# Performance work log

Hardware: AMD Instinct MI355X
Metric: run time of the kernel (lower is better)

## Reference

```python
"""Hybrid bidirectional encoder layer (Hymba-style parallel head groups): a short gated centred convolution group and a bidirectional RWKV-7 time-mixing group share one combined input projection and one output projection. Each layer uses DeepNorm post-normalisation.

Inputs:  x_prompt (BATCH, SEQ, D_MODEL), x_sample (DEC_BATCH, DEC_SEQ, D_MODEL), then the shared weights.
Outputs: (y_prompt (BATCH, SEQ, D_MODEL), y_sample (DEC_BATCH, DEC_SEQ, D_MODEL)).
"""
import jax, jax.numpy as jnp
from jax import lax

D_MODEL = 1024
BATCH = 8
SEQ = 2048
DEPTH = 1
DEC_BATCH = 2
DEC_SEQ = 16384

EXPAND = 2
D_MIX = EXPAND * D_MODEL
D_CONV = D_MIX // 2
D_RWKV = D_MIX - D_CONV
HEAD_DIM = 64
N_HEADS = D_RWKV // HEAD_DIM
CONV_WIDTH = 3
R_DECAY = 64
R_ICLR = 64
N_DIRS = 2
N_CONV_IN = 4 * D_CONV
N_RWKV_IN = 4 * D_RWKV + N_DIRS * R_DECAY + N_DIRS * R_ICLR
N_IN = N_CONV_IN + N_RWKV_IN
LN_EPS = 1e-5
LNX_EPS = 64e-5
DN_ALPHA = (2.0 * DEPTH) ** 0.25
DN_BETA = (8.0 * DEPTH) ** -0.25


def layer_norm(x, g, b, eps=LN_EPS):
    xf = x.astype(jnp.float32)
    mu = jnp.mean(xf, -1, keepdims=True)
    var = jnp.mean(jnp.square(xf - mu), -1, keepdims=True)
    return ((xf - mu) * lax.rsqrt(var + eps) * g.astype(jnp.float32) + b.astype(jnp.float32)).astype(x.dtype)


def shift_prev(u):
    return jnp.pad(u, ((0, 0), (1, 0), (0, 0)))[:, :-1]


def shift_next(u):
    return jnp.pad(u, ((0, 0), (0, 1), (0, 0)))[:, 1:]


def short_conv_branch(u, conv_w, conv_b):
    h, bg, cg, z = jnp.split(u, 4, axis=-1)
    p = cg * h
    q = conv_w[0] * shift_prev(p) + conv_w[1] * p + conv_w[2] * shift_next(p) + conv_b
    return bg * q * jax.nn.silu(z)


def rwkv7_scan(r, w, k, v, kk, a):
    xs = tuple(jnp.moveaxis(t, 2, 0) for t in (r, w, k, v, kk, a))
    d, b, _, h, n = r.shape

    def step(S, inp):
        r_t, w_t, k_t, v_t, kk_t, a_t = inp
        sa = jnp.einsum('dbhvk,dbhk->dbhv', S, kk_t)
        S = (S * w_t[..., None, :]
             - sa[..., :, None] * (kk_t * a_t)[..., None, :]
             + v_t[..., :, None] * k_t[..., None, :])
        return S, jnp.einsum('dbhvk,dbhk->dbhv', S, r_t)

    S0 = jnp.zeros((d, b, h, n, n), jnp.float32)
    _, ys = lax.scan(step, S0, xs)
    return jnp.moveaxis(ys, 0, 2)


def rwkv7_branch(u, mu, w0, w_up, a0, a_up, k_k, k_a, r_k, lnx_g, lnx_b):
    out_dtype = u.dtype
    u = u.astype(jnp.float32)
    B, T, _ = u.shape
    c = 0.5 * (shift_prev(u) + shift_next(u))
    m = u + mu.astype(jnp.float32) * (c - u)
    r, k, v, z, lw, la = jnp.split(
        m, [D_RWKV, 2 * D_RWKV, 3 * D_RWKV, 4 * D_RWKV, 4 * D_RWKV + N_DIRS * R_DECAY], axis=-1)
    lw = lw.reshape(B, T, N_DIRS, R_DECAY)
    la = la.reshape(B, T, N_DIRS, R_ICLR)
    wlog = -jax.nn.softplus(-(w0.astype(jnp.float32)
                              + jnp.einsum('btdr,drc->btdc', jnp.tanh(lw), w_up.astype(jnp.float32)))) - 0.5
    decay = jnp.exp(-jnp.exp(wlog))
    a = jax.nn.sigmoid(a0.astype(jnp.float32) + jnp.einsum('btdr,drc->btdc', la, a_up.astype(jnp.float32)))
    kk = (k * k_k.astype(jnp.float32)).reshape(B, T, N_HEADS, HEAD_DIM)
    kk = kk / jnp.maximum(jnp.sqrt(jnp.sum(kk * kk, -1, keepdims=True)), 1e-12)
    kd = k[:, :, None, :] * (1.0 + (a - 1.0) * k_a.astype(jnp.float32))

    def dir_stack(t):
        t = jnp.moveaxis(t, 2, 0).reshape(N_DIRS, B, T, N_HEADS, HEAD_DIM)
        return jnp.stack([t[0], t[1, :, ::-1]])

    def shared(t):
        return jnp.broadcast_to(t.reshape(B, T, 1, -1), (B, T, N_DIRS, t.shape[-1] if t.ndim == 3 else -1))

    kk_flat = kk.reshape(B, T, D_RWKV)
    ys = rwkv7_scan(dir_stack(shared(r)), dir_stack(decay), dir_stack(kd),
                    dir_stack(shared(v)), dir_stack(shared(kk_flat)), dir_stack(a))
    y = ys[0] + ys[1, :, ::-1]
    mean = jnp.mean(y, -1, keepdims=True)
    var = jnp.mean(jnp.square(y - mean), -1, keepdims=True)
    yn = (y - mean) * lax.rsqrt(var + LNX_EPS)
    yn = yn * lnx_g.astype(jnp.float32).reshape(N_HEADS, HEAD_DIM) + lnx_b.astype(jnp.float32).reshape(N_HEADS, HEAD_DIM)
    rh = r.reshape(B, T, N_HEADS, HEAD_DIM)
    kbar = (0.5 * (kd[:, :, 0] + kd[:, :, 1])).reshape(B, T, N_HEADS, HEAD_DIM)
    vh = v.reshape(B, T, N_HEADS, HEAD_DIM)
    bonus = jnp.sum(rh * kbar * r_k.astype(jnp.float32), -1, keepdims=True) * vh
    out = (yn + bonus).reshape(B, T, D_RWKV) * jax.nn.silu(z)
    return out.astype(out_dtype)


def encoder_layer(x, w_in, conv_w, conv_b, shift_mu, w0, w_up, a0, a_up, k_k, k_a, r_k,
                  lnx_g, lnx_b, w_out, ln_g, ln_b):
    u = jnp.einsum('btd,dn->btn', x, w_in)
    y_conv = short_conv_branch(u[..., :N_CONV_IN], conv_w, conv_b)
    y_rwkv = rwkv7_branch(u[..., N_CONV_IN:], shift_mu, w0, w_up, a0, a_up, k_k, k_a, r_k, lnx_g, lnx_b)
    y = jnp.einsum('btm,md->btd', jnp.concatenate([y_conv, y_rwkv], -1), w_out)
    return layer_norm(DN_ALPHA * x + y, ln_g, ln_b)


def trunk(x, emb_ln_g, emb_ln_b, w_in, conv_w, conv_b, shift_mu, w0, w_up, a0, a_up, k_k, k_a, r_k,
          lnx_g, lnx_b, w_out, ln_g, ln_b):
    x = layer_norm(x, emb_ln_g, emb_ln_b)
    for l in range(DEPTH):
        x = encoder_layer(x, w_in[l], conv_w[l], conv_b[l], shift_mu[l], w0[l], w_up[l], a0[l], a_up[l],
                          k_k[l], k_a[l], r_k[l], lnx_g[l], lnx_b[l], w_out[l], ln_g[l], ln_b[l])
    return x


def setup_inputs(seed: int = 0) -> dict:
    key = jax.random.key(seed)
    ks = jax.random.split(key, 20)
    nrm = jax.random.normal
    L = DEPTH
    f32 = jnp.float32
    return {
        "x_prompt": nrm(ks[0], (BATCH, SEQ, D_MODEL), f32),
        "x_sample": nrm(ks[1], (DEC_BATCH, DEC_SEQ, D_MODEL), f32),
        "emb_ln_g": 1.0 + 0.02 * nrm(ks[2], (D_MODEL,), f32),
        "emb_ln_b": 0.02 * nrm(ks[3], (D_MODEL,), f32),
        "w_in": nrm(ks[4], (L, D_MODEL, N_IN), f32) * D_MODEL ** -0.5,
        "conv_w": nrm(ks[5], (L, CONV_WIDTH, D_CONV), f32) * CONV_WIDTH ** -0.5,
        "conv_b": 0.02 * nrm(ks[6], (L, D_CONV), f32),
        "shift_mu": jax.random.uniform(ks[7], (L, N_RWKV_IN), f32, 0.0, 1.0),
        "w0": jax.random.uniform(ks[8], (L, N_DIRS, D_RWKV), f32, -6.5, -1.5),
        "w_up": nrm(ks[9], (L, N_DIRS, R_DECAY, D_RWKV), f32) * 0.1 * R_DECAY ** -0.5,
        "a0": 0.1 * nrm(ks[10], (L, N_DIRS, D_RWKV), f32),
        "a_up": nrm(ks[11], (L, N_DIRS, R_ICLR, D_RWKV), f32) * R_ICLR ** -0.5,
        "k_k": 0.85 + 0.02 * nrm(ks[12], (L, D_RWKV), f32),
        "k_a": 1.0 + 0.02 * nrm(ks[13], (L, D_RWKV), f32),
        "r_k": 0.1 * nrm(ks[14], (L, N_HEADS, HEAD_DIM), f32),
        "lnx_g": 1.0 + 0.02 * nrm(ks[15], (L, D_RWKV), f32),
        "lnx_b": 0.02 * nrm(ks[16], (L, D_RWKV), f32),
        "w_out": nrm(ks[17], (L, D_MIX, D_MODEL), f32) * (D_MIX ** -0.5) * DN_BETA,
        "ln_g": 1.0 + 0.02 * nrm(ks[18], (L, D_MODEL), f32),
        "ln_b": 0.02 * nrm(ks[19], (L, D_MODEL), f32),
    }


def reference(x_prompt, x_sample, emb_ln_g, emb_ln_b, w_in, conv_w, conv_b, shift_mu, w0, w_up, a0, a_up,
              k_k, k_a, r_k, lnx_g, lnx_b, w_out, ln_g, ln_b):
    y_prompt = trunk(x_prompt, emb_ln_g, emb_ln_b, w_in, conv_w, conv_b, shift_mu, w0, w_up, a0, a_up,
                     k_k, k_a, r_k, lnx_g, lnx_b, w_out, ln_g, ln_b)
    y_sample = trunk(x_sample, emb_ln_g, emb_ln_b, w_in, conv_w, conv_b, shift_mu, w0, w_up, a0, a_up,
                     k_k, k_a, r_k, lnx_g, lnx_b, w_out, ln_g, ln_b)
    return (y_prompt, y_sample)
```

## Files before the change

kernel.hip:

```cpp
#include <hip/hip_runtime.h>
#include <hip/hip_cooperative_groups.h>
#include <cstdio>
#include <cstdint>
namespace cg = cooperative_groups;
namespace pg8 {
#define PG8_LAS __attribute__((address_space(3)))
typedef unsigned short bf16_t;
typedef short bf16x8 __attribute__((ext_vector_type(8)));
typedef float f32x4 __attribute__((ext_vector_type(4)));
typedef unsigned u32x4 __attribute__((ext_vector_type(4)));
constexpr int BM = 256, BK = 64, HALF = 128, HTB = HALF * BK * 2  , STAGE_BYTES = 8 * HTB, NXCD = 8, WGM = 4;

__host__ __device__ __forceinline__ int lds_byte(int r, int c) { const int st = (r >> 4) * 2 + (c >> 5), rr = r & 15, cc = c & 31, ob = rr * 64 + cc * 2; return st * 1024 + (ob ^ (((ob >> 9) & 1) << 5)); }
__host__ __device__ __forceinline__ void stage_rc(int b, int& R, int& C) { const int st = b / 1024, sb = b % 1024, swz = sb ^ (((sb >> 9) & 1) << 5); R = (st >> 1) * 16 + swz / 64; C = (st & 1) * 32 + (swz % 64) / 2; }
__host__ __device__ __forceinline__ int perm32(int rho) { const int n = rho >> 4, i = rho & 15; return 8 * (i >> 2) + 4 * n + (i & 3); }

struct Unit { int pm, pn; };
struct Gemm { const bf16_t* A; const bf16_t* Bt; int M, N, K; };

struct StaticOrder {
    int nM, nN, nwg, G, c;
    __host__ __device__ void init(int M, int N, int G_, int c_) { nM = M / BM; nN = N / BM; nwg = nM * nN; G = G_; c = c_; }
    __host__ __device__ bool next(int i, Unit& u) const {
        const long L = (long)i * G + c; if (L >= nwg) return false;
// ... 162 lines not shown
typedef float f32x2e __attribute__((ext_vector_type(2)));
__device__ __forceinline__ unsigned cvtpk_(float lo, float hi) { f32x2e v = {lo, hi}; bf16x2e_t b = __builtin_convertvector(v, bf16x2e_t); return __builtin_bit_cast(unsigned, b); }
__device__ __forceinline__ float shx(float v, int lane, int o) { return __int_as_float(__builtin_amdgcn_ds_bpermute((lane ^ o) << 2, __float_as_int(v))); }
__device__ __forceinline__ float wsum(float v, int lane) {
#pragma unroll
    for (int o = 32; o; o >>= 1) v += shx(v, lane, o);
    return v;
}
__device__ __forceinline__ float sigmoidf_(float x) { return 1.f / (1.f + __expf(-x)); }
__device__ __forceinline__ float siluf_(float x) { return x * sigmoidf_(x); }
__device__ __forceinline__ float rl(float v, int l) { return __int_as_float(__builtin_amdgcn_readlane(__float_as_int(v), l)); }

__device__ __forceinline__ void slab_info(int s, int& tok0, int& nseq, int& T) { if (s == 0) { tok0 = 0; nseq = 8; T = 2048; } else { tok0 = SLAB * s; nseq = 1; T = 16384; } }
__device__ __forceinline__ const float* slab_x(KP p, int s) { return s == 0 ? p->in[I_XP] : p->in[I_XS] + (size_t)(s - 1) * SLAB * D; }

__device__ __forceinline__ int orig_col(int jv) {
    if (jv >= 4096) return jv;
    const int pn = jv >> 8, bj = (jv >> 7) & 1, wc = (jv >> 5) & 3, fq = (jv >> 3) & 3, n = (jv >> 2) & 1, j = jv & 3;
    return (2 * bj + n) * 1024 + 64 * pn + 16 * wc + 4 * fq + j;
}

__device__ void phase_weights(KP p, int wid0) {
    KP_FRESH(p);
    int gt = blockIdx.x * 512 + hw_tid(wid0); asm volatile("" : "+v"(gt)); const int nt = gridDim.x * 512;
    bf16_t* win = (bf16_t*)(p->ws + WS_WIN); bf16_t* wout = (bf16_t*)(p->ws + WS_WOUT);
    const float* w_in = p->in[I_WIN]; const float* w_out = p->in[I_WOUT];
    for (int idx = gt; idx < NIN * 128; idx += nt) {
        const int jv = idx % NIN, kg = idx / NIN, oc = orig_col(jv);
        float v[8];
#pragma unroll
        for (int i = 0; i < 8; ++i) v[i] = w_in[(size_t)(kg * 8 + i) * NIN + oc];
        u32x4 w; w.x = pk2(v[0], v[1]); w.y = pk2(v[2], v[3]); w.z = pk2(v[4], v[5]); w.w = pk2(v[6], v[7]);
        *(u32x4*)(win + (size_t)jv * D + kg * 8) = w;
    }
    for (int idx = gt; idx < D * 256; idx += nt) {
        const int n = idx % D, kg = idx / D;
        float v[8];
#pragma unroll
        for (int i = 0; i < 8; ++i) v[i] = w_out[(size_t)(kg * 8 + i) * D + n];
        u32x4 w; w.x = pk2(v[0], v[1]); w.y = pk2(v[2], v[3]); w.z = pk2(v[4], v[5]); w.w = pk2(v[6], v[7]);
        *(u32x4*)(wout + (size_t)n * 2048 + kg * 8) = w;
    }
}

__device__ __forceinline__ bf16_t* xn_buf(KP p, int s) { return s == 1 ? (bf16_t*)(p->out + (size_t)2 * SLAB * D) : (bf16_t*)(p->ws + WS_XN); }
__device__ __forceinline__ void phase_ln(KP p, int s, int wid0, int wg0) {
    KP_FRESH(p);
    int tid_ = hw_tid(wid0); asm volatile("" : "+v"(tid_)); int lane = tid_ & 63; const int gw = ((int)blockIdx.x - wg0) * 8 + (tid_ >> 6), nw = ((int)gridDim.x - wg0) * 8;
    const float* x = slab_x(p, s); bf16_t* xn = xn_buf(p, s); float* stats = (float*)(p->ws + WS_STATS) + (size_t)s * SLAB * 2;
    const float4* g4 = (const float4*)p->in[I_EG]; const float4* b4 = (const float4*)p->in[I_EB];
    for (int gi = gw; gi < SLAB / 4; gi += nw) {
        const int r0 = gi * 4;
        asm volatile("" : "+v"(lane));
        float4 v[4][4];
#pragma unroll
        for (int k = 0; k < 4; ++k)
#pragma unroll
            for (int i = 0; i < 4; ++i) v[k][i] = ((const float4*)(x + (size_t)(r0 + k) * D))[lane + 64 * i];
#pragma unroll
        for (int k = 0; k < 4; ++k) {
            const int r = r0 + k;
            float sum = 0.f;
#pragma unroll
            for (int i = 0; i < 4; ++i) sum += v[k][i].x + v[k][i].y + v[k][i].z + v[k][i].w;
            const float mean = wsum(sum, lane) * (1.f / 1024.f);
            float sq = 0.f;
#pragma unroll
            for (int i = 0; i < 4; ++i) { float a = v[k][i].x - mean, b = v[k][i].y - mean, c = v[k][i].z - mean, d = v[k][i].w - mean; sq += a * a + b * b + c * c + d * d; }
            const float rstd = rsqrtf(wsum(sq, lane) * (1.f / 1024.f) + 1e-5f);
            if (lane == 0) { stats[r * 2] = mean; stats[r * 2 + 1] = rstd; }
#pragma unroll
            for (int i = 0; i < 4; ++i) {
                const float4 g = g4[lane + 64 * i], b = b4[lane + 64 * i];
                u32x2 w; w.x = cvtpk_((v[k][i].x - mean) * rstd * g.x + b.x, (v[k][i].y - mean) * rstd * g.y + b.y);
                w.y = cvtpk_((v[k][i].z - mean) * rstd * g.z + b.z, (v[k][i].w - mean) * rstd * g.w + b.w);
                *(u32x2*)(xn + (size_t)r * D + (lane + 64 * i) * 4) = w;
            }
        }
    }
}

struct EpiU {
    static constexpr bool PERM = true, AFTER_DRAIN = false;
    bf16_t* U; bf16_t* TMP;
    __device__ __forceinline__ void operator()(const f32x4 (&acc)[2][2][4][2], const pg8::Unit& u, int wr, int wc, int fr, int fq) const {
        const int row0 = u.pm * 256 + wr * 64 + fr;
        if (u.pn < 16) {
            const int ch0 = 64 * u.pn + 16 * wc + 4 * fq;
#pragma unroll
            for (int ai = 0; ai < 2; ++ai)
#pragma unroll
                for (int m = 0; m < 4; ++m) {
                    bf16_t* rowp = U + (size_t)(row0 + ai * 128 + m * 16) * UW + ch0;
                    const f32x4 h = acc[ai][0][m][0], B = acc[ai][0][m][1], C = acc[ai][1][m][0], z = acc[ai][1][m][1];
                    float pp[4], gg[4];
#pragma unroll
                    for (int j = 0; j < 4; ++j) { pp[j] = C[j] * h[j]; gg[j] = B[j] * siluf_(z[j]); }
                    u32x2 w0; w0.x = pk2(pp[0], pp[1]); w0.y = pk2(pp[2], pp[3]);
                    u32x2 w1; w1.x = pk2(gg[0], gg[1]); w1.y = pk2(gg[2], gg[3]);
                    *(u32x2*)rowp = w0; *(u32x2*)(rowp + 1024) = w1;
                }
        } else {
            const int col0 = 256 * (u.pn - 16) + 32 * wc + 8 * fq; const bool zt = (u.pn >= 28) && (u.pn < 32);
#pragma unroll
            for (int ai = 0; ai < 2; ++ai)
#pragma unroll
                for (int m = 0; m < 4; ++m) {
                    bf16_t* rowp = zt ? U + (size_t)(row0 + ai * 128 + m * 16) * UW + URW + col0 : TMP + (size_t)(row0 + ai * 128 + m * 16) * 4352 + col0;
#pragma unroll
                    for (int bj = 0; bj < 2; ++bj) {
                        const f32x4 v0 = acc[ai][bj][m][0], v1 = acc[ai][bj][m][1];
                        u32x4 w; w.x = pk2(v0[0], v0[1]); w.y = pk2(v0[2], v0[3]); w.z = pk2(v1[0], v1[1]); w.w = pk2(v1[2], v1[3]);
                        *(u32x4*)(rowp + bj * 128) = w;
                    }
                }
        }
    }
};

struct EpiOut {
    static constexpr bool PERM = true, AFTER_DRAIN = false;
    float* out; const float* x; const float* stats; const float* eg; const float* eb;
    __device__ __forceinline__ void operator()(const f32x4 (&acc)[2][2][4][2], const pg8::Unit& u, int wr, int wc, int fr, int fq) const {
        const int row0 = u.pm * 256 + wr * 64 + fr, col0 = u.pn * 256 + wc * 32 + 8 * fq;
#pragma unroll
        for (int ai = 0; ai < 2; ++ai)
#pragma unroll
            for (int m = 0; m < 4; ++m) {
                const int row = row0 + ai * 128 + m * 16;
                const float mean = stats[row * 2], rstd = stats[row * 2 + 1];
#pragma unroll
                for (int bj = 0; bj < 2; ++bj)
#pragma unroll
                    for (int n = 0; n < 2; ++n) {
                        const int c = col0 + bj * 128 + 4 * n;
                        const float4 xv = *(const float4*)(x + (size_t)row * D + c), g = *(const float4*)(eg + c), b = *(const float4*)(eb + c);
                        const f32x4 a = acc[ai][bj][m][n];
                        float4 o;
                        o.x = DN_ALPHA * ((xv.x - mean) * rstd * g.x + b.x) + a[0]; o.y = DN_ALPHA * ((xv.y - mean) * rstd * g.y + b.y) + a[1];
                        o.z = DN_ALPHA * ((xv.z - mean) * rstd * g.z + b.z) + a[2]; o.w = DN_ALPHA * ((xv.w - mean) * rstd * g.w + b.w) + a[3];
                        *(float4*)(out + (size_t)row * D + c) = o;
                    }
            }
    }
};

typedef short bf16x8 __attribute__((ext_vector_type(8)));
typedef short s16x4 __attribute__((ext_vector_type(4)));
typedef __bf16 bf16x2_t __attribute__((ext_vector_type(2)));
typedef float f32x2 __attribute__((ext_vector_type(2)));
#define MFMA16(a, b, c) __builtin_amdgcn_mfma_f32_16x16x32_bf16((a), (b), (c), 0, 0, 0)
#define DI __device__ __forceinline__
constexpr int IMG_STRIDE = 144;
constexpr int WG_FRAG = 0;
constexpr int WG_CONST = 16384;
constexpr int WV_BASE = 16384 + 2560;
constexpr int WV_BYTES = 3 * 16 * IMG_STRIDE + 256;
static_assert(WV_BASE + 8 * WV_BYTES <= LDS_BYTES, "scan LDS map");

DI unsigned cvtpk(float lo, float hi) { f32x2 v = {lo, hi}; bf16x2_t b = __builtin_convertvector(v, bf16x2_t); return __builtin_bit_cast(unsigned, b); }
DI bf16x8 mkfrag(unsigned a, unsigned b, unsigned c, unsigned d) { u32x4 w = {a, b, c, d}; return __builtin_bit_cast(bf16x8, w); }
DI bf16x8 frag_f4(f32x4 a, f32x4 b) { return mkfrag(cvtpk(a[0], a[1]), cvtpk(a[2], a[3]), cvtpk(b[0], b[1]), cvtpk(b[2], b[3])); }
DI float bperm(float v, int srclane) { return __int_as_float(__builtin_amdgcn_ds_bpermute(srclane << 2, __float_as_int(v))); }
DI float lo16(unsigned w) { return __uint_as_float(w << 16); }
DI float hi16(unsigned w) { return __uint_as_float(w & 0xffff0000u); }
template <int CTRL> DI float dpp0(float x) { return __int_as_float(__builtin_amdgcn_update_dpp(0, __float_as_int(x), CTRL, 0xf, 0xf, true)); }
template <int CTRL> DI float dpp1(float x) { return __int_as_float(__builtin_amdgcn_update_dpp(0x3f800000, __float_as_int(x), CTRL, 0xf, 0xf, false)); }
DI float fsig(float x) { return __builtin_amdgcn_rcpf(1.f + __expf(-x)); }
DI f32x4 ld4(const bf16_t* ur) { const u32x2 c = *(const u32x2*)ur; return (f32x4){lo16(c.x), hi16(c.x), lo16(c.y), hi16(c.y)}; }

DI void split_frag(f32x4 a, f32x4 b, bf16x8& hi, bf16x8& lo) {
    f32x4 ah, bh;
    unsigned w[4] = {cvtpk(a[0], a[1]), cvtpk(a[2], a[3]), cvtpk(b[0], b[1]), cvtpk(b[2], b[3])};
    ah[0] = lo16(w[0]); ah[1] = hi16(w[0]); ah[2] = lo16(w[1]); ah[3] = hi16(w[1]); bh[0] = lo16(w[2]); bh[1] = hi16(w[2]); bh[2] = lo16(w[3]); bh[3] = hi16(w[3]);
    hi = mkfrag(w[0], w[1], w[2], w[3]); lo = frag_f4(a - ah, b - bh);
}
struct ChunkIn { u32x2 k[4], r[4], v[4]; bf16x8 tl[2], la[2]; };
template <int PASS> DI void chunk_load(ChunkIn& c, const bf16_t* ur, int h, int d, int q) {
#pragma unroll
    for (int n = 0; n < 4; ++n) {
        c.k[n] = *(const u32x2*)(ur + 1024 + h * 64 + 16 * n + 4 * q);
        if (PASS == 2) { c.v[n] = *(const u32x2*)(ur + 2048 + h * 64 + 16 * n + 4 * q); c.r[n] = *(const u32x2*)(ur + h * 64 + 16 * n + 4 * q); }
    }
#pragma unroll
    for (int ks = 0; ks < 2; ++ks) { const bf16_t* ul = ur + 4096 + d * 64 + 32 * ks + 8 * q; c.tl[ks] = *(const bf16x8*)ul; c.la[ks] = *(const bf16x8*)(ul + 128); }
}
DI f32x4 up4(u32x2 c) { return (f32x4){lo16(c.x), hi16(c.x), lo16(c.y), hi16(c.y)}; }
template <int PASS>
__device__ void phase_scan(KP p, int s, unsigned char* ldsg, int wid0) {
    KP_FRESH(p);
    const int wid = wid0;
    int tok0, nseq, T; slab_info(s, tok0, nseq, T);
    const int LS = 256, lgseg = (s == 0) ? 3 : 6, nseg = 1 << lgseg, nblk = (nseq * 32 << lgseg) >> 3;
    const bf16_t* U = (const bf16_t*)(p->ws + WS_U);
    bf16_t* YS = (bf16_t*)(p->ws + WS_YS); float* BON = (float*)(p->ws + WS_BON);
    float* PQ = (float*)(p->ws + WS_PQ); const float* SST = (const float*)(p->ws + WS_SST);
    float* cst = (float*)(ldsg + WG_CONST);
    const int wo = WV_BASE + wid * WV_BYTES;
// ... 258 lines not shown
            CR_PUT(ra, g);
            if (g + 14 < nsteps) CR_ISSUE(ra, g + 14);
            if (g + 7 < nsteps) CR_PUT(rb, g + 7);
        }
#undef CR_ISSUE
#undef CR_PUT
    } else {
        f32x4 S[4];
#pragma unroll
        for (int mt = 0; mt < 4; ++mt) S[mt] = (f32x4){0.f, 0.f, 0.f, 0.f};
        for (int g = 0; g < nseg; ++g) {
            const size_t item = (size_t)chain * nseg + g;
#pragma unroll
            for (int mt = 0; mt < 4; ++mt) *(f32x4*)(SST + item * 4096 + ((mt * 4 + nt) * 64 + lane) * 4) = S[mt];
            if (g == nsteps) break;
            const int slot = g % CR_SLOTS; const unsigned gen = 2u * (unsigned)(g / CR_SLOTS); unsigned sp = 0;
            while (flags[slot] != gen + 1u && ++sp < (1u << 20)) __builtin_amdgcn_s_sleep(1);
            bf16x8 ah[4][2]; f32x4 qv[4];
#pragma unroll
            for (int mt = 0; mt < 4; ++mt) {
                qv[mt] = *(const f32x4*)(ldsg + slot * CR_SLOT_BYTES + (8 + mt) * 1024 + lane * 16);
#pragma unroll
                for (int ks = 0; ks < 2; ++ks) ah[mt][ks] = *(const bf16x8*)(ldsg + slot * CR_SLOT_BYTES + (mt * 2 + ks) * 1024 + lane * 16);
            }
            asm volatile("s_waitcnt lgkmcnt(0)" ::: "memory"); __builtin_amdgcn_wave_barrier();
            if (lane == 0) flags[slot] = gen + 2u;
            bf16x8 bh[2], bl[2];
            split_frag(S[0], S[1], bh[0], bl[0]); split_frag(S[2], S[3], bh[1], bl[1]);
#pragma unroll
            for (int mt = 0; mt < 4; ++mt) {
                f32x4 acc = qv[mt];
#pragma unroll
                for (int ks = 0; ks < 2; ++ks) { acc = MFMA16(ah[mt][ks], bh[ks], acc); acc = MFMA16(ah[mt][ks], bl[ks], acc); }
                S[mt] = acc;
            }
        }
    }
}

__device__ void phase_combine(KP p, int s, int wid0) {
    KP_FRESH(p);
    int tid_ = hw_tid(wid0); asm volatile("" : "+v"(tid_));
    const int lane = tid_ & 63, wid = tid_ >> 6, fr = lane & 15, q = lane >> 4;
    int tok0, nseq, T; slab_info(s, tok0, nseq, T);
    const int lgseg = (s == 0) ? 3 : 6, nseg = 1 << lgseg, nwork = nseq * 32 * 4;
    const float* PQ = (const float*)(p->ws + WS_PQ); float* SST = (float*)(p->ws + WS_SST);
    for (int wk = blockIdx.x * 8 + wid; wk < nwork; wk += gridDim.x * 8) {
        const int nt = wk & 3, chain = wk >> 2;
        f32x4 S[4];
#pragma unroll
        for (int mt = 0; mt < 4; ++mt) S[mt] = (f32x4){0.f, 0.f, 0.f, 0.f};
        struct CStep { bf16x8 ah[4][2]; f32x4 q[4]; };
#define CMB_LOAD(c, gg) do { const int g_ = (gg) < nseg - 1 ? (gg) : nseg - 2; const unsigned char* b_ = (const unsigned char*)(PQ + ((size_t)chain * nseg + g_) * 8192); \
        _Pragma("unroll") for (int mt = 0; mt < 4; ++mt) { (c).q[mt] = *(const f32x4*)(b_ + 16384 + ((mt * 4 + nt) * 64 + lane) * 16); \
            _Pragma("unroll") for (int ks = 0; ks < 2; ++ks) (c).ah[mt][ks] = *(const bf16x8*)(b_ + (((mt * 2 + ks) * 2 + 0) * 64 + lane) * 16); } } while (0)
        CStep c0, c1, c2;
        CMB_LOAD(c0, 0); CMB_LOAD(c1, 1); CMB_LOAD(c2, 2);
        for (int g = 0; g < nseg; ++g) {
            const size_t item = (size_t)chain * nseg + g;
#pragma unroll
            for (int mt = 0; mt < 4; ++mt) *(f32x4*)(SST + item * 4096 + ((mt * 4 + nt) * 64 + lane) * 4) = S[mt];
            if (g == nseg - 1) break;
            const CStep cc = c0; c0 = c1; c1 = c2;
            CMB_LOAD(c2, g + 3);
            bf16x8 bh[2], bl[2];
            split_frag(S[0], S[1], bh[0], bl[0]); split_frag(S[2], S[3], bh[1], bl[1]);
#pragma unroll
            for (int mt = 0; mt < 4; ++mt) {
                f32x4 acc = cc.q[mt];
#pragma unroll
                for (int ks = 0; ks < 2; ++ks) { acc = MFMA16(cc.ah[mt][ks], bh[ks], acc); acc = MFMA16(cc.ah[mt][ks], bl[ks], acc); }
                S[mt] = acc;
            }
        }
#undef CMB_LOAD
    }
}

DI void unpack8(u32x4 w, float (&f)[8]) { f[0] = lo16(w.x); f[1] = hi16(w.x); f[2] = lo16(w.y); f[3] = hi16(w.y); f[4] = lo16(w.z); f[5] = hi16(w.z); f[6] = lo16(w.w); f[7] = hi16(w.w); }
__device__ void phase_shift(KP p, int s, int wid0) {
    KP_FRESH(p);
    int tid_ = hw_tid(wid0); asm volatile("" : "+v"(tid_));
    int tok0, nseq, T; slab_info(s, tok0, nseq, T);
    const bf16_t* TMP = (const bf16_t*)(p->ws + WS_TMP); bf16_t* U = (bf16_t*)(p->ws + WS_U);
    const float* mu = p->in[I_MU];
    const int gt = blockIdx.x * 512 + tid_, nt = gridDim.x * 512;
    for (int unit = gt; unit < 416 * (SLAB / 16); unit += nt) {
        const int cg0 = unit % 416, cg = cg0 < 384 ? cg0 : cg0 + 128, rb = unit / 416, c0 = cg * 8, r0 = rb * 16;
        const bool tanh_cols = (c0 >= 4096) && (c0 < 4096 + 128);
        float m[8];
        { const f32x4 a = *(const f32x4*)(mu + c0), b = *(const f32x4*)(mu + c0 + 4); m[0] = a[0]; m[1] = a[1]; m[2] = a[2]; m[3] = a[3]; m[4] = b[0]; m[5] = b[1]; m[6] = b[2]; m[7] = b[3]; }
        const bf16_t* src = TMP + (size_t)r0 * 4352 + c0; bf16_t* dst = U + (size_t)r0 * UW + URW + c0;
        const int t0 = r0 & (T - 1);
        u32x4 raw[18];
        raw[0] = (t0 > 0) ? *(const u32x4*)(src - 4352) : (u32x4){0u, 0u, 0u, 0u};
#pragma unroll
        for (int i = 0; i < 16; ++i) raw[i + 1] = *(const u32x4*)(src + (size_t)i * 4352);
        raw[17] = (t0 + 16 < T) ? *(const u32x4*)(src + (size_t)16 * 4352) : (u32x4){0u, 0u, 0u, 0u};
        float prev[8], cur[8], nxt[8];
        unpack8(raw[0], prev); unpack8(raw[1], cur);
#pragma unroll
        for (int i = 0; i < 16; ++i) {
            unpack8(raw[i + 2], nxt);
            float o[8];
#pragma unroll
            for (int e = 0; e < 8; ++e) {
                float v = cur[e] + m[e] * (0.5f * (prev[e] + nxt[e]) - cur[e]);
                if (tanh_cols) v = 1.f - 2.f * __builtin_amdgcn_rcpf(1.f + __expf(2.f * v));
                o[e] = v; prev[e] = cur[e]; cur[e] = nxt[e];
            }
            *(u32x4*)(dst + (size_t)i * UW) = (u32x4){cvtpk(o[0], o[1]), cvtpk(o[2], o[3]), cvtpk(o[4], o[5]), cvtpk(o[6], o[7])};
        }
    }
}

__device__ void phase_post(KP p, int s, int wid0) {
    KP_FRESH(p);
    int tid_ = hw_tid(wid0); asm volatile("" : "+v"(tid_));
    const int lane = tid_ & 63, gw = blockIdx.x * 8 + (tid_ >> 6), nw = gridDim.x * 8;
    int tok0, nseq, T; slab_info(s, tok0, nseq, T);
    const bf16_t* U = (const bf16_t*)(p->ws + WS_U);
    const bf16_t* YS = (const bf16_t*)(p->ws + WS_YS); const float* BON = (const float*)(p->ws + WS_BON);
    bf16_t* ymix = (bf16_t*)(p->ws + WS_YMIX);
    for (int unit = gw; unit < (SLAB / 16) * 2; unit += nw) {
        const int half = unit & 1, r0 = (unit >> 1) * 16, c0 = half * 512 + lane * 8, h = c0 >> 6;
        float cw0[8], cw1[8], cw2[8], cbv[8], lg[8], lb[8];
        {
            const float* cw = p->in[I_CW]; const float* cb = p->in[I_CB]; const float* g = p->in[I_LXG]; const float* b = p->in[I_LXB];
#pragma unroll
            for (int e = 0; e < 8; ++e) { cw0[e] = cw[c0 + e]; cw1[e] = cw[1024 + c0 + e]; cw2[e] = cw[2048 + c0 + e]; cbv[e] = cb[c0 + e]; lg[e] = g[c0 + e]; lb[e] = b[c0 + e]; }
        }
        const int t0 = r0 & (T - 1);
        const bf16_t* up = U + (size_t)r0 * UW + c0;
        float pprev[8], pcur[8], pnxt[8], zprev[8], zcur[8], znxt[8], muz[8];
        if (t0 > 0) { unpack8(*(const u32x4*)(up - UW), pprev); unpack8(*(const u32x4*)(up - UW + URW + 3072), zprev); } else { for (int e = 0; e < 8; ++e) { pprev[e] = 0.f; zprev[e] = 0.f; } }
        unpack8(*(const u32x4*)up, pcur); unpack8(*(const u32x4*)(up + URW + 3072), zcur);
        { const float* mu = p->in[I_MU];
#pragma unroll
          for (int e = 0; e < 8; ++e) muz[e] = mu[3072 + c0 + e]; }
        for (int ib = 0; ib < 16; ib += 4) {
            u32x4 rp[4], rg[4], rv[4], rz[4], ry0[4], ry1[4]; float bonv[4];
#pragma unroll
            for (int r = 0; r < 4; ++r) {
                const int i = ib + r, row = r0 + i;
                const bf16_t* ur = up + (size_t)i * UW;
                rp[r] = (t0 + i < T - 1) ? *(const u32x4*)(ur + UW) : (u32x4){0u, 0u, 0u, 0u};
                rz[r] = (t0 + i < T - 1) ? *(const u32x4*)(ur + UW + URW + 3072) : (u32x4){0u, 0u, 0u, 0u};
                rg[r] = *(const u32x4*)(ur + 1024); rv[r] = *(const u32x4*)(ur + URW + 2048);
                ry0[r] = *(const u32x4*)(YS + (size_t)row * DR + c0); ry1[r] = *(const u32x4*)(YS + ((size_t)SLAB + row) * DR + c0);
                bonv[r] = BON[(size_t)row * 16 + h] + BON[((size_t)SLAB + row) * 16 + h];
            }
#pragma unroll
            for (int r = 0; r < 4; ++r) {
                const int row = r0 + ib + r;
                float gg[8], vv[8], zz[8], y[8], y1[8];
                unpack8(rp[r], pnxt); unpack8(rg[r], gg); unpack8(rv[r], vv); unpack8(rz[r], znxt); unpack8(ry0[r], y); unpack8(ry1[r], y1);
#pragma unroll
                for (int e = 0; e < 8; ++e) { zz[e] = zcur[e] + muz[e] * (0.5f * (zprev[e] + znxt[e]) - zcur[e]); zprev[e] = zcur[e]; zcur[e] = znxt[e]; }
                const float bon = bonv[r];
#pragma unroll
                for (int e = 0; e < 8; ++e) y[e] += y1[e];
                float sum = 0.f;
#pragma unroll
                for (int e = 0; e < 8; ++e) sum += y[e];
                sum += shx(sum, lane, 1); sum += shx(sum, lane, 2); sum += shx(sum, lane, 4);
                const float mean = sum * (1.f / 64.f);
                float sq = 0.f;
#pragma unroll
                for (int e = 0; e < 8; ++e) { const float dl = y[e] - mean; sq += dl * dl; }
                sq += shx(sq, lane, 1); sq += shx(sq, lane, 2); sq += shx(sq, lane, 4);
                const float rstd = rsqrtf(sq * (1.f / 64.f) + 64e-5f);
                float oc[8], orw[8];
#pragma unroll
                for (int e = 0; e < 8; ++e) {
                    oc[e] = gg[e] * (cw0[e] * pprev[e] + cw1[e] * pcur[e] + cw2[e] * pnxt[e] + cbv[e]);
                    orw[e] = ((y[e] - mean) * rstd * lg[e] + lb[e] + bon * vv[e]) * (zz[e] * fsig(zz[e]));
                    pprev[e] = pcur[e]; pcur[e] = pnxt[e];
                }
                *(u32x4*)(ymix + (size_t)row * 2048 + c0) = (u32x4){cvtpk(oc[0], oc[1]), cvtpk(oc[2], oc[3]), cvtpk(oc[4], oc[5]), cvtpk(oc[6], oc[7])};
                *(u32x4*)(ymix + (size_t)row * 2048 + 1024 + c0) = (u32x4){cvtpk(orw[0], orw[1]), cvtpk(orw[2], orw[3]), cvtpk(orw[4], orw[5]), cvtpk(orw[6], orw[7])};
            }
        }
    }
}

__device__ void phase_lnout(KP p, int s, int wid0) {
    KP_FRESH(p);
    int tid_ = hw_tid(wid0); asm volatile("" : "+v"(tid_)); int lane = tid_ & 63; const int gw = blockIdx.x * 8 + (tid_ >> 6), nw = gridDim.x * 8;
    float* out = p->out + (size_t)s * SLAB * D;
    const float4* g4 = (const float4*)p->in[I_LG]; const float4* b4 = (const float4*)p->in[I_LB];
    for (int r0 = gw; r0 < SLAB; r0 += 4 * nw) {
        asm volatile("" : "+v"(lane));
        float4 v[4][4];
#pragma unroll
        for (int k = 0; k < 4; ++k)
// ... 48 lines not shown
}
__device__ __forceinline__ void xcd_barrier_complete(unsigned* bar, unsigned x, unsigned& nloc, unsigned& nx) {
    const unsigned G = gridDim.x * gridDim.y * gridDim.z;
    unsigned sum, cnt, mine, sp = 0u;
    for (;;) {
        sum = 0u; cnt = 0u; mine = 0u;
#pragma unroll
        for (unsigned j = 0; j < 16; ++j) { const unsigned c = xb_ld(&bar[XB_XCNT(j)]); sum += c; cnt += (c > 0u) ? 1u : 0u; mine = (j == x) ? c : mine; }
        if (sum == G) break;
        __builtin_amdgcn_s_sleep(1);
        if ((++sp & 255u) == 0u) { if (xb_ld(&bar[XB_TMO])) break; if (sp > XB_SPIN_CAP) { atomicAdd(&bar[XB_TMO], 1u); break; } }
    }
    nloc = mine > 0u ? mine : 1u; nx = cnt > 0u ? cnt : 1u;
}

__device__ __forceinline__ void xcd_barrier(const XcdBarrier& b) {
    asm volatile("s_waitcnt vmcnt(0)" ::: "memory");
    __syncthreads();
    if (threadIdx.x == 0) {
        unsigned* bar = b.bar;
        __builtin_amdgcn_s_waitcnt(0);
        unsigned nloc = b.st[0], nx = b.st[1];
        if (nloc == 0u) { xcd_barrier_complete(bar, b.x, nloc, nx); b.st[0] = nloc; b.st[1] = nx; }
        const unsigned old = xb_add(&bar[XB_XSUB(b.x)], 1u);
        const unsigned gen = old / nloc;
        if (old + 1u == (gen + 1u) * nloc) {
            __builtin_amdgcn_fence(__ATOMIC_RELEASE, "agent");
            asm volatile("s_waitcnt vmcnt(0)" ::: "memory");
            const unsigned og = xb_add(&bar[XB_TOP], 1u);
            const unsigned tg = og / nx;
            if (og + 1u == (tg + 1u) * nx) xb_add(&bar[XB_TOPGEN], 1u);
            else XB_SPIN(xb_ld(&bar[XB_TOPGEN]) == tg, bar);
            __builtin_amdgcn_fence(__ATOMIC_ACQUIRE, "agent");
            xb_add(&bar[XB_XGEN(b.x)], 1u);
            asm volatile("s_waitcnt vmcnt(0)" ::: "memory");
        } else {
            XB_SPIN(xb_ld(&bar[XB_XGEN(b.x)]) == gen, bar);
            __builtin_amdgcn_fence(__ATOMIC_ACQUIRE, "agent");
            asm volatile("s_waitcnt vmcnt(0)" ::: "memory");
        }
    }
    __syncthreads();
}

#ifndef REP_SHIFT
#define REP_SHIFT 1
#endif
#ifndef REP_G2
#define REP_G2 1
#endif
#ifndef REP_SCAN
#define REP_SCAN 1
#endif
#ifndef REP_POST
#define REP_POST 1
#endif
#ifndef REP_G1
#define REP_G1 1
#endif
#define GBAR() xcd_barrier(bar)
__global__ void __launch_bounds__(512, 2) fwd_megakernel(Params p_unused) {
    extern __shared__ __attribute__((aligned(16))) unsigned char lds_raw[];
    PG8_LAS unsigned char* lds = (PG8_LAS unsigned char*)lds_raw;
    cg::grid_group grid = cg::this_grid();
    KP p = (KP)__builtin_amdgcn_kernarg_segment_ptr();
    if (threadIdx.x < 2) ((volatile LAS unsigned*)(lds + LDS_BYTES - 64))[threadIdx.x] = 0u;
    __syncthreads();
    {
        unsigned* bw = (unsigned*)(((const Params __attribute__((address_space(4)))*)__builtin_amdgcn_kernarg_segment_ptr())->ws + WS_BAR);
        if (blockIdx.x == 0) { for (int w = threadIdx.x; w < XCD_BAR_WORDS; w += 512) __hip_atomic_store(bw + w, 0u, __ATOMIC_RELAXED, __HIP_MEMORY_SCOPE_AGENT); __threadfence(); }
        grid.sync();
    }
    XcdBarrier bar = xcd_barrier_post((unsigned*)(((const Params __attribute__((address_space(4)))*)__builtin_amdgcn_kernarg_segment_ptr())->ws + WS_BAR), (volatile LAS unsigned*)(lds + LDS_BYTES - 64));
    const int wid0 = __builtin_amdgcn_readfirstlane((int)threadIdx.x >> 6);
    phase_weights(p, wid0);
    for (int s = -1; s < 3; ++s) {
        if (s == 0) GBAR();
        if (s >= 0)
        for (int rep = 0; rep < REP_G1; ++rep) {
            if (rep) GBAR();
            KP_FRESH(p);
            pg8::Gemm g; g.A = xn_buf(p, s); g.Bt = (const bf16_t*)(p->ws + WS_WIN); g.M = SLAB; g.N = NIN; g.K = D;
            pg8::StaticOrder S; S.init(g.M, g.N, gridDim.x, blockIdx.x);
            EpiU E; E.U = (bf16_t*)(p->ws + WS_U); E.TMP = (bf16_t*)(p->ws + WS_TMP);
            pg8::gemm_phase<EpiU, pg8::StaticOrder, true, true>(lds, g, S, E, wid0);
        }
        {
            const int wg0 = (s >= 0 && gridDim.x > 64) ? 64 : 0;
            if (s < 2 && (int)blockIdx.x >= wg0) phase_ln(p, s + 1, wid0, wg0);
        }
        if (s < 0) continue;
        GBAR();
        for (int rep = 0; rep < REP_SHIFT; ++rep) {
        phase_shift(p, s, wid0);
        GBAR();
        }
        for (int rep = 0; rep < REP_SCAN; ++rep) {
        phase_scan<1>(p, s, lds_raw, wid0);
        GBAR();
        if (s > 0 && gridDim.x >= 128) phase_combine_ring(p, s, wid0, lds_raw); else phase_combine(p, s, wid0);
        GBAR();
        phase_scan<2>(p, s, lds_raw, wid0);
        GBAR();
        }
        for (int rep = 0; rep < REP_POST; ++rep) {
        phase_post(p, s, wid0);
        GBAR();
        }
        for (int rep = 0; rep < REP_G2; ++rep) {
            if (rep) GBAR();
            KP_FRESH(p);
            pg8::Gemm g; g.A = (const bf16_t*)(p->ws + WS_YMIX); g.Bt = (const bf16_t*)(p->ws + WS_WOUT); g.M = SLAB; g.N = D; g.K = 2048;
            pg8::StaticOrder S; S.init(g.M, g.N, gridDim.x, blockIdx.x);
            EpiOut E; E.out = p->out + (size_t)s * SLAB * D; E.x = slab_x(p, s); E.stats = (const float*)(p->ws + WS_STATS) + (size_t)s * SLAB * 2; E.eg = p->in[I_EG]; E.eb = p->in[I_EB];
            pg8::gemm_phase<EpiOut, pg8::StaticOrder, true, true>(lds, g, S, E, wid0);
        }
        GBAR();
        phase_lnout(p, s, wid0);
    }
}

extern "C" void kernel_launch(void* const* d_in, const int* in_sizes, int n_in, void* d_out, int out_size, void* d_ws, size_t ws_size, hipStream_t stream) {
    static int grid_blocks = 0;
    if (!grid_blocks) {
        int dev = 0, cus = 0, per_cu = 0;
        hipGetDevice(&dev);
        hipDeviceGetAttribute(&cus, hipDeviceAttributeMultiprocessorCount, dev);
        hipFuncSetAttribute((const void*)fwd_megakernel, hipFuncAttributeMaxDynamicSharedMemorySize, LDS_BYTES);
        hipOccupancyMaxActiveBlocksPerMultiprocessor(&per_cu, (const void*)fwd_megakernel, 512, LDS_BYTES);
        if (per_cu < 1) per_cu = 1;
        if (per_cu > 1) per_cu = 1;
        grid_blocks = cus * per_cu;
    }
    Params p{};
    for (int i = 0; i < 20; ++i) p.in[i] = (const float*)d_in[i];
    p.out = (float*)d_out; p.ws = (unsigned char*)d_ws;
    void* args[] = {&p};
    hipError_t e = hipLaunchCooperativeKernel((const void*)fwd_megakernel, dim3(grid_blocks), dim3(512), args, LDS_BYTES, stream);
    if (e != hipSuccess) fprintf(stderr, "cooperative launch failed: %s (grid %d)\n", hipGetErrorString(e), grid_blocks);
}
```

Baseline: 2.268 ms.

## Fuse token-shift mixing into input-projection GEMM epilogue using DPP neighbour exchange

The token-shift interpolation (and tanh on one column block) for the RWKV inputs moves into the GEMM epilogue. It uses DPP row shifts to get neighbouring token values inside each 64-row wave tile. Only the boundary rows of each 64-row block are written to a small scratch buffer, and the shift phase now only fixes up the first and last rows of each block. This removes the full bf16 round-trip of the large TMP activation tensor through global memory. In exchange it adds epilogue ALU and DPP work and relies on the row-to-lane mapping of the MFMA fragments.

```diff
diff --git a/kernel.hip b/kernel.hip
--- a/kernel.hip
+++ b/kernel.hip
@@ -268,7 +268,7 @@
 
 struct EpiU {
     static constexpr bool PERM = true, AFTER_DRAIN = false;
-    bf16_t* U; bf16_t* TMP;
+    bf16_t* U; bf16_t* TMP; const float* mu;
     __device__ __forceinline__ void operator()(const f32x4 (&acc)[2][2][4][2], const pg8::Unit& u, int wr, int wc, int fr, int fq) const {
         const int row0 = u.pm * 256 + wr * 64 + fr;
         if (u.pn < 16) {
@@ -288,18 +288,58 @@
                 }
         } else {
             const int col0 = 256 * (u.pn - 16) + 32 * wc + 8 * fq; const bool zt = (u.pn >= 28) && (u.pn < 32);
-#pragma unroll
-            for (int ai = 0; ai < 2; ++ai)
-#pragma unroll
-                for (int m = 0; m < 4; ++m) {
-                    bf16_t* rowp = zt ? U + (size_t)(row0 + ai * 128 + m * 16) * UW + URW + col0 : TMP + (size_t)(row0 + ai * 128 + m * 16) * 4352 + col0;
+            if (zt) {
+#pragma unroll
+                for (int ai = 0; ai < 2; ++ai)
+#pragma unroll
+                    for (int m = 0; m < 4; ++m) {
+                        bf16_t* rowp = U + (size_t)(row0 + ai * 128 + m * 16) * UW + URW + col0;
+#pragma unroll
+                        for (int bj = 0; bj < 2; ++bj) {
+                            const f32x4 v0 = acc[ai][bj][m][0], v1 = acc[ai][bj][m][1];
+                            u32x4 w; w.x = pk2(v0[0], v0[1]); w.y = pk2(v0[2], v0[3]); w.z = pk2(v1[0], v1[1]); w.w = pk2(v1[2], v1[3]);
+                            *(u32x4*)(rowp + bj * 128) = w;
+                        }
+                    }
+            } else {
+#define EPI_DPP(old_, src_, ctrl_) __int_as_float(__builtin_amdgcn_update_dpp(__float_as_int(old_), __float_as_int(src_), ctrl_, 0xf, 0xf, false))
+#pragma unroll
+                for (int ai = 0; ai < 2; ++ai)
 #pragma unroll
                     for (int bj = 0; bj < 2; ++bj) {
-                        const f32x4 v0 = acc[ai][bj][m][0], v1 = acc[ai][bj][m][1];
-                        u32x4 w; w.x = pk2(v0[0], v0[1]); w.y = pk2(v0[2], v0[3]); w.z = pk2(v1[0], v1[1]); w.w = pk2(v1[2], v1[3]);
-                        *(u32x4*)(rowp + bj * 128) = w;
+                        const int cb = col0 + bj * 128;
+                        const f32x4 mu0 = *(const f32x4*)(mu + cb), mu1 = *(const f32x4*)(mu + cb + 4);
+                        const bool th = (u.pn == 32) && (bj == 0);
+                        const int blk = 4 * u.pm + 2 * ai + wr;
+#pragma unroll
+                        for (int m = 0; m < 4; ++m) {
+                            u32x4 wv;
+#pragma unroll
+                            for (int n = 0; n < 2; ++n) {
+                                const f32x4 cur = acc[ai][bj][m][n], mun = n ? mu1 : mu0;
+                                f32x4 o;
+#pragma unroll
+                                for (int j = 0; j < 4; ++j) {
+                                    const float po = (m > 0) ? EPI_DPP(0.f, acc[ai][bj][m > 0 ? m - 1 : 0][n][j], 0x121) : 0.f;
+                                    const float no = (m < 3) ? EPI_DPP(0.f, acc[ai][bj][m < 3 ? m + 1 : 3][n][j], 0x12F) : 0.f;
+                                    const float pv = EPI_DPP(po, cur[j], 0x111), nx = EPI_DPP(no, cur[j], 0x101);
+                                    float v = cur[j] + mun[j] * (0.5f * (pv + nx) - cur[j]);
+                                    if (th) v = 1.f - 2.f * __builtin_amdgcn_rcpf(1.f + __builtin_amdgcn_exp2f(2.88539008f * v));
+                                    o[j] = v;
+                                }
+                                if (n == 0) { wv.x = pk2(o[0], o[1]); wv.y = pk2(o[2], o[3]); } else { wv.z = pk2(o[0], o[1]); wv.w = pk2(o[2], o[3]); }
+                            }
+                            *(u32x4*)(U + (size_t)(row0 + ai * 128 + m * 16) * UW + URW + cb) = wv;
+                            if ((m == 0 && fr < 2) || (m == 3 && fr >= 14)) {
+                                const int w4 = (m == 0) ? fr : fr - 12;
+                                const f32x4 v0 = acc[ai][bj][m][0], v1 = acc[ai][bj][m][1];
+                                u32x4 w; w.x = pk2(v0[0], v0[1]); w.y = pk2(v0[2], v0[3]); w.z = pk2(v1[0], v1[1]); w.w = pk2(v1[2], v1[3]);
+                                *(u32x4*)(TMP + ((size_t)blk * 4 + w4) * 4352 + cb) = w;
+                            }
+                        }
                     }
-                }
+#undef EPI_DPP
+            }
         }
     }
 };
@@ -724,35 +764,31 @@
     KP_FRESH(p);
     int tid_ = hw_tid(wid0); asm volatile("" : "+v"(tid_));
     int tok0, nseq, T; slab_info(s, tok0, nseq, T);
-    const bf16_t* TMP = (const bf16_t*)(p->ws + WS_TMP); bf16_t* U = (bf16_t*)(p->ws + WS_U);
+    const bf16_t* SB = (const bf16_t*)(p->ws + WS_TMP); bf16_t* U = (bf16_t*)(p->ws + WS_U);
     const float* mu = p->in[I_MU];
     const int gt = blockIdx.x * 512 + tid_, nt = gridDim.x * 512;
-    for (int unit = gt; unit < 416 * (SLAB / 16); unit += nt) {
-        const int cg0 = unit % 416, cg = cg0 < 384 ? cg0 : cg0 + 128, rb = unit / 416, c0 = cg * 8, r0 = rb * 16;
+    for (int unit = gt; unit < 416 * 512; unit += nt) {
+        const int cg0 = unit % 416, cg = cg0 < 384 ? cg0 : cg0 + 128, be = unit / 416, blk = be >> 1, e = be & 1, c0 = cg * 8;
+        const int r = blk * 64 + (e ? 63 : 0), t = r & (T - 1);
         const bool tanh_cols = (c0 >= 4096) && (c0 < 4096 + 128);
-        float m[8];
+        const bf16_t* sb = SB + (size_t)blk * 4 * 4352 + c0;
+        float prev[8], cur[8], nxt[8], m[8];
         { const f32x4 a = *(const f32x4*)(mu + c0), b = *(const f32x4*)(mu + c0 + 4); m[0] = a[0]; m[1] = a[1]; m[2] = a[2]; m[3] = a[3]; m[4] = b[0]; m[5] = b[1]; m[6] = b[2]; m[7] = b[3]; }
-        const bf16_t* src = TMP + (size_t)r0 * 4352 + c0; bf16_t* dst = U + (size_t)r0 * UW + URW + c0;
-        const int t0 = r0 & (T - 1);
-        u32x4 raw[18];
-        raw[0] = (t0 > 0) ? *(const u32x4*)(src - 4352) : (u32x4){0u, 0u, 0u, 0u};
-#pragma unroll
-        for (int i = 0; i < 16; ++i) raw[i + 1] = *(const u32x4*)(src + (size_t)i * 4352);
-        raw[17] = (t0 + 16 < T) ? *(const u32x4*)(src + (size_t)16 * 4352) : (u32x4){0u, 0u, 0u, 0u};
-        float prev[8], cur[8], nxt[8];
-        unpack8(raw[0], prev); unpack8(raw[1], cur);
-#pragma unroll
-        for (int i = 0; i < 16; ++i) {
-            unpack8(raw[i + 2], nxt);
-            float o[8];
-#pragma unroll
-            for (int e = 0; e < 8; ++e) {
-                float v = cur[e] + m[e] * (0.5f * (prev[e] + nxt[e]) - cur[e]);
-                if (tanh_cols) v = 1.f - 2.f * __builtin_amdgcn_rcpf(1.f + __expf(2.f * v));
-                o[e] = v; prev[e] = cur[e]; cur[e] = nxt[e];
-            }
-            *(u32x4*)(dst + (size_t)i * UW) = (u32x4){cvtpk(o[0], o[1]), cvtpk(o[2], o[3]), cvtpk(o[4], o[5]), cvtpk(o[6], o[7])};
-        }
+        if (e == 0) {
+            if (t > 0) unpack8(*(const u32x4*)(sb - 4352), prev); else { for (int k = 0; k < 8; ++k) prev[k] = 0.f; }
+            unpack8(*(const u32x4*)sb, cur); unpack8(*(const u32x4*)(sb + 4352), nxt);
+        } else {
+            unpack8(*(const u32x4*)(sb + 2 * 4352), prev); unpack8(*(const u32x4*)(sb + 3 * 4352), cur);
+            if (t < T - 1) unpack8(*(const u32x4*)(sb + 4 * 4352), nxt); else { for (int k = 0; k < 8; ++k) nxt[k] = 0.f; }
+        }
+        float o[8];
+#pragma unroll
+        for (int k = 0; k < 8; ++k) {
+            float v = cur[k] + m[k] * (0.5f * (prev[k] + nxt[k]) - cur[k]);
+            if (tanh_cols) v = 1.f - 2.f * __builtin_amdgcn_rcpf(1.f + __expf(2.f * v));
+            o[k] = v;
+        }
+        *(u32x4*)(U + (size_t)r * UW + URW + c0) = (u32x4){cvtpk(o[0], o[1]), cvtpk(o[2], o[3]), cvtpk(o[4], o[5]), cvtpk(o[6], o[7])};
     }
 }
 
@@ -967,7 +1003,7 @@
             KP_FRESH(p);
             pg8::Gemm g; g.A = xn_buf(p, s); g.Bt = (const bf16_t*)(p->ws + WS_WIN); g.M = SLAB; g.N = NIN; g.K = D;
             pg8::StaticOrder S; S.init(g.M, g.N, gridDim.x, blockIdx.x);
-            EpiU E; E.U = (bf16_t*)(p->ws + WS_U); E.TMP = (bf16_t*)(p->ws + WS_TMP);
+            EpiU E; E.U = (bf16_t*)(p->ws + WS_U); E.TMP = (bf16_t*)(p->ws + WS_TMP); E.mu = p->in[I_MU];
             pg8::gemm_phase<EpiU, pg8::StaticOrder, true, true>(lds, g, S, E, wid0);
         }
         {
```

Result: no change. 2.226 ms (-1.8%).
